# Kernel tuning notes

Hardware: AMD Instinct MI355X
Metric: run time of the kernel (lower is better)

## Reference

```python
"""Two consecutive layers of a hybrid autoregressive decoder, one inference step serving a prompt group and a sample group with the same weights.

Layer i uses token mixer (i mod 2): layer 0 = Griffin recurrent block (width-4 causal depthwise conv + RG-LRU), layer 1 = sliding-window (128) grouped-query attention with learned per-head sinks and ALiBi. Each mixer branch is widened Mamba-style: its input projection also emits a SiLU gate path that multiplies the branch output before the output projection, so a layer is a single pre-RMSNorm mixer sub-layer with a plain residual add. After it, the per-layer input embedding p[i] is projected to D_MODEL, multiplied by sigmoid(RMSNorm(h) @ W_gate) and added to the residual. A final RMSNorm ends the trunk.

Inputs:
  x_prompt (BATCH, SEQ, D_MODEL), positions 0..SEQ-1
  x_sample (DEC_BATCH, DEC_SEQ, D_MODEL), positions PAST_LEN..PAST_LEN+DEC_SEQ-1
  p_prompt (DEPTH, BATCH, SEQ, 256), p_sample (DEPTH, DEC_BATCH, DEC_SEQ, 256)
  state_lru_h (N_A, DEC_BATCH, D_RNN): RG-LRU hidden state after position PAST_LEN-1
  state_conv (N_A, DEC_BATCH, CONV_W-1, D_RNN): conv-input rows of positions PAST_LEN-3..PAST_LEN-1
  cache_k, cache_v (N_B, DEC_BATCH, WINDOW, N_KV, HEAD_DIM): keys / values of positions PAST_LEN-WINDOW..PAST_LEN-1, in position order
  then the weights.
Returns the tuple
  (y_prompt (BATCH, SEQ, D_MODEL), y_sample (DEC_BATCH, DEC_SEQ, D_MODEL),
   new_lru_h_prompt (N_A, BATCH, D_RNN), new_conv_prompt (N_A, BATCH, CONV_W-1, D_RNN),
   new_k_prompt (N_B, BATCH, WINDOW, N_KV, HEAD_DIM), new_v_prompt (N_B, BATCH, WINDOW, N_KV, HEAD_DIM),
   new_lru_h_sample (N_A, DEC_BATCH, D_RNN), new_conv_sample (N_A, DEC_BATCH, CONV_W-1, D_RNN),
   new_k_sample (N_B, DEC_BATCH, WINDOW, N_KV, HEAD_DIM), new_v_sample (N_B, DEC_BATCH, WINDOW, N_KV, HEAD_DIM)).
"""
import jax
import jax.numpy as jnp
from jax import lax

D_MODEL = 1024
BATCH = 2
SEQ = 8192
DEPTH = 2
DEC_BATCH = 128
DEC_SEQ = 4

N_MIXERS = 2
N_A = (DEPTH + 1) // 2
N_B = DEPTH // 2
D_PLE = 256
EPS = 1e-6
D_RNN = D_MODEL
N_LRU_BLOCKS = 8
LRU_BLOCK = D_RNN // N_LRU_BLOCKS
CONV_W = 4
LRU_C = 8.0
HEAD_DIM = 64
N_HEADS = D_MODEL // HEAD_DIM
N_KV = N_HEADS // 4
GROUP = N_HEADS // N_KV
Q_W = N_HEADS * HEAD_DIM
KV_W = N_KV * HEAD_DIM
D_ATT = Q_W
WINDOW = 128
BLOCK = 128
ALIBI_MAX = 8.0
NEG_INF = -1e30


def _rmsnorm(x, g):
    xf = x.astype(jnp.float32)
    xf = xf * lax.rsqrt(jnp.mean(xf * xf, axis=-1, keepdims=True) + EPS)
    return (xf * g.astype(jnp.float32)).astype(x.dtype)


def _alibi_slopes():
    return jnp.exp2(-ALIBI_MAX * jnp.arange(1, N_HEADS + 1, dtype=jnp.float32) / N_HEADS)


def _causal_conv(x, prev, w, b):
    T = x.shape[1]
    xp = jnp.concatenate([prev.astype(x.dtype), x], axis=1)
    y = b
    for k in range(CONV_W):
        y = y + xp[:, k:k + T] * w[k]
    return y, xp[:, -(CONV_W - 1):]


def _block_diag(x, w, b):
    xb = x.reshape(x.shape[:-1] + (N_LRU_BLOCKS, LRU_BLOCK))
    return jnp.einsum('...nc,ncd->...nd', xb, w).reshape(x.shape) + b


def _rg_lru(xc, h0, wr, br, wi, bi, lam):
    xf = xc.astype(jnp.float32)
    r = jax.nn.sigmoid(_block_diag(xf, wr.astype(jnp.float32), br.astype(jnp.float32)))
    i = jax.nn.sigmoid(_block_diag(xf, wi.astype(jnp.float32), bi.astype(jnp.float32)))
    log_a = -LRU_C * r * jax.nn.softplus(-lam.astype(jnp.float32))
    a = jnp.exp(log_a)
    b = jnp.sqrt(-jnp.expm1(2.0 * log_a)) * (i * xf)
    b = b.at[:, 0].add(a[:, 0] * h0.astype(jnp.float32))

    def combine(left, right):
        return left[0] * right[0], right[0] * left[1] + right[1]

    _, h = lax.associative_scan(combine, (a, b), axis=1)
    return h, h[:, -1]


def _mixer_a(u, h0, conv_prev, w_in, cw, cb, wr, br, wi, bi, lam, w_out):
    xg = u @ w_in
    xb, gate = xg[..., :D_RNN], xg[..., D_RNN:]
    xc, conv_new = _causal_conv(xb, conv_prev, cw, cb)
    h, h_last = _rg_lru(xc, h0, wr, br, wi, bi, lam)
    y = (h.astype(u.dtype) * jax.nn.silu(gate)) @ w_out
    return y, h_last, conv_new


def _sink_attention(q, k, v, dist, valid, sinks, slopes):
    s = jnp.einsum('...qkgd,...skd->...kgqs', q.astype(jnp.float32), k.astype(jnp.float32)) * (HEAD_DIM ** -0.5)
    s = s - slopes[:, :, None, None] * dist.astype(jnp.float32)
    s = jnp.where(valid, s, NEG_INF)
    sink_col = jnp.broadcast_to(sinks.astype(jnp.float32)[:, :, None, None], s.shape[:-1] + (1,))
    p = jax.nn.softmax(jnp.concatenate([s, sink_col], axis=-1), axis=-1)[..., :-1]
    return jnp.einsum('...kgqs,...skd->...qkgd', p, v.astype(jnp.float32))


def _mixer_b(u, kbuf, vbuf, w_in, sinks, w_out):
    Bn, T, _ = u.shape
    proj = u @ w_in
    q = proj[..., :Q_W].reshape(Bn, T, N_KV, GROUP, HEAD_DIM)
    k = proj[..., Q_W:Q_W + KV_W].reshape(Bn, T, N_KV, HEAD_DIM)
    v = proj[..., Q_W + KV_W:Q_W + 2 * KV_W].reshape(Bn, T, N_KV, HEAD_DIM)
    gate = proj[..., Q_W + 2 * KV_W:]
    sink = sinks.reshape(N_KV, GROUP)
    slopes = _alibi_slopes().reshape(N_KV, GROUP)
    if kbuf is None:
        nb = T // BLOCK
        qb = q.reshape(Bn, nb, BLOCK, N_KV, GROUP, HEAD_DIM)
        kb = k.reshape(Bn, nb, BLOCK, N_KV, HEAD_DIM)
        vb = v.reshape(Bn, nb, BLOCK, N_KV, HEAD_DIM)

        def band(xb):
            prev = jnp.concatenate([jnp.zeros_like(xb[:, :1]), xb[:, :-1]], axis=1)
            return jnp.concatenate([prev, xb], axis=2)

        qi = jnp.arange(BLOCK)[:, None]
        si = jnp.arange(2 * BLOCK)[None, :]
        dist = BLOCK + qi - si
        blk = jnp.arange(nb)[:, None, None]
        valid = (dist >= 0) & (dist < WINDOW) & ((blk - 1) * BLOCK + si >= 0)
        o = _sink_attention(qb, band(kb), band(vb), dist, valid[:, None, None], sink, slopes)
        new_k, new_v = k[:, -WINDOW:], v[:, -WINDOW:]
    else:
        W = kbuf.shape[1]
        k_all = jnp.concatenate([kbuf.astype(k.dtype), k], axis=1)
        v_all = jnp.concatenate([vbuf.astype(v.dtype), v], axis=1)
        qi = jnp.arange(T)[:, None]
        si = jnp.arange(W + T)[None, :]
        dist = W + qi - si
        valid = (dist >= 0) & (dist < WINDOW)
        o = _sink_attention(q, k_all, v_all, dist, valid, sink, slopes)
        new_k, new_v = k_all[:, -WINDOW:], v_all[:, -WINDOW:]
    o = o.reshape(Bn, T, Q_W).astype(u.dtype)
    return (o * jax.nn.silu(gate)) @ w_out, new_k, new_v


def _trunk(x, p, lru_h, conv_st, kc, vc, weights):
    (norm_g, final_norm_g, ple_norm_g, w_ple_gate, w_ple_proj, w_in_a, conv_w_a, conv_b_a,
     w_rgate, b_rgate, w_igate, b_igate, lru_lambda, w_out_a, w_in_b, sinks, w_out_b) = weights
    Bn = x.shape[0]
    new_h, new_conv, new_k, new_v = [], [], [], []
    h = x
    for i in range(DEPTH):
        j = i // N_MIXERS
        u = _rmsnorm(h, norm_g[i])
        if i % N_MIXERS == 0:
            h0 = jnp.zeros((Bn, D_RNN), jnp.float32) if lru_h is None else lru_h[j]
            cprev = jnp.zeros((Bn, CONV_W - 1, D_RNN), x.dtype) if conv_st is None else conv_st[j]
            y, hl, cn = _mixer_a(u, h0, cprev, w_in_a[j], conv_w_a[j], conv_b_a[j], w_rgate[j], b_rgate[j],
                                 w_igate[j], b_igate[j], lru_lambda[j], w_out_a[j])
            new_h.append(hl)
            new_conv.append(cn)
        else:
            y, nk, nv = _mixer_b(u, None if kc is None else kc[j], None if vc is None else vc[j],
                                 w_in_b[j], sinks[j], w_out_b[j])
            new_k.append(nk)
            new_v.append(nv)
        h = h + y
        gate = jax.nn.sigmoid((_rmsnorm(h, ple_norm_g[i]) @ w_ple_gate[i]).astype(jnp.float32)).astype(h.dtype)
        h = h + gate * (p[i] @ w_ple_proj[i])
    return (_rmsnorm(h, final_norm_g), jnp.stack(new_h), jnp.stack(new_conv), jnp.stack(new_k), jnp.stack(new_v))


def setup_inputs(seed: int = 0) -> dict:
    key = jax.random.key(seed)
    ks = jax.random.split(key, 26)

    def nrm(k, shape, scale):
        return jax.random.normal(k, shape, jnp.float32) * scale

    a0 = jax.random.uniform(ks[20], (N_A, D_RNN), jnp.float32, 0.9, 0.999)
    s0 = a0 ** (1.0 / LRU_C)
    return {
        'x_prompt': nrm(ks[0], (BATCH, SEQ, D_MODEL), 1.0),
        'x_sample': nrm(ks[1], (DEC_BATCH, DEC_SEQ, D_MODEL), 1.0),
        'p_prompt': nrm(ks[2], (DEPTH, BATCH, SEQ, D_PLE), 1.0),
        'p_sample': nrm(ks[3], (DEPTH, DEC_BATCH, DEC_SEQ, D_PLE), 1.0),
        'state_lru_h': nrm(ks[4], (N_A, DEC_BATCH, D_RNN), 0.5),
        'state_conv': nrm(ks[5], (N_A, DEC_BATCH, CONV_W - 1, D_RNN), 1.0),
        'cache_k': nrm(ks[6], (N_B, DEC_BATCH, WINDOW, N_KV, HEAD_DIM), 1.0),
        'cache_v': nrm(ks[7], (N_B, DEC_BATCH, WINDOW, N_KV, HEAD_DIM), 1.0),
        'norm_g': 1.0 + nrm(ks[8], (DEPTH, D_MODEL), 0.02),
        'final_norm_g': 1.0 + nrm(ks[9], (D_MODEL,), 0.02),
        'ple_norm_g': 1.0 + nrm(ks[10], (DEPTH, D_MODEL), 0.02),
        'w_ple_gate': nrm(ks[11], (DEPTH, D_MODEL, D_MODEL), D_MODEL ** -0.5),
        'w_ple_proj': nrm(ks[12], (DEPTH, D_PLE, D_MODEL), D_PLE ** -0.5),
        'w_in_a': nrm(ks[13], (N_A, D_MODEL, 2 * D_RNN), D_MODEL ** -0.5),
        'conv_w_a': nrm(ks[14], (N_A, CONV_W, D_RNN), CONV_W ** -0.5),
        'conv_b_a': nrm(ks[15], (N_A, D_RNN), 0.01),
        'w_rgate': nrm(ks[16], (N_A, N_LRU_BLOCKS, LRU_BLOCK, LRU_BLOCK), LRU_BLOCK ** -0.5),
        'b_rgate': nrm(ks[17], (N_A, D_RNN), 0.01),
        'w_igate': nrm(ks[18], (N_A, N_LRU_BLOCKS, LRU_BLOCK, LRU_BLOCK), LRU_BLOCK ** -0.5),
        'b_igate': nrm(ks[19], (N_A, D_RNN), 0.01),
        'lru_lambda': jnp.log(s0) - jnp.log1p(-s0),
        'w_out_a': nrm(ks[21], (N_A, D_RNN, D_MODEL), D_RNN ** -0.5),
        'w_in_b': nrm(ks[22], (N_B, D_MODEL, Q_W + 2 * KV_W + D_ATT), D_MODEL ** -0.5),
        'sinks': nrm(ks[23], (N_B, N_HEADS), 0.5),
        'w_out_b': nrm(ks[24], (N_B, D_ATT, D_MODEL), D_ATT ** -0.5),
    }


def reference(x_prompt, x_sample, p_prompt, p_sample, state_lru_h, state_conv, cache_k, cache_v,
              norm_g, final_norm_g, ple_norm_g, w_ple_gate, w_ple_proj, w_in_a, conv_w_a, conv_b_a,
              w_rgate, b_rgate, w_igate, b_igate, lru_lambda, w_out_a, w_in_b, sinks, w_out_b):
    weights = (norm_g, final_norm_g, ple_norm_g, w_ple_gate, w_ple_proj, w_in_a, conv_w_a, conv_b_a,
               w_rgate, b_rgate, w_igate, b_igate, lru_lambda, w_out_a, w_in_b, sinks, w_out_b)
    y_prompt, h_p, conv_p, k_p, v_p = _trunk(x_prompt, p_prompt, None, None, None, None, weights)
    y_sample, h_s, conv_s, k_s, v_s = _trunk(x_sample, p_sample, state_lru_h, state_conv, cache_k, cache_v, weights)
    return (y_prompt, y_sample, h_p, conv_p, k_p, v_p, h_s, conv_s, k_s, v_s)
```

## Files before the change

kernel.hip:

```cpp
#include <hip/hip_runtime.h>
#include <hip/hip_cooperative_groups.h>
#include <cstdio>
#include <cstdint>
namespace cg = cooperative_groups;
namespace pg8 {
#define PG8_LAS __attribute__((address_space(3)))
typedef unsigned short bf16_t;
typedef short bf16x8 __attribute__((ext_vector_type(8)));
typedef float f32x4 __attribute__((ext_vector_type(4)));
typedef unsigned u32x4 __attribute__((ext_vector_type(4)));
constexpr int BM = 256, BK = 64, HALF = 128, HTB = HALF * BK * 2  , STAGE_BYTES = 8 * HTB, NXCD = 8, WGM = 8;

__host__ __device__ __forceinline__ int lds_byte(int r, int c) { const int st = (r >> 4) * 2 + (c >> 5), rr = r & 15, cc = c & 31, ob = rr * 64 + cc * 2; return st * 1024 + (ob ^ (((ob >> 9) & 1) << 5)); }
__host__ __device__ __forceinline__ void stage_rc(int b, int& R, int& C) { const int st = b / 1024, sb = b % 1024, swz = sb ^ (((sb >> 9) & 1) << 5); R = (st >> 1) * 16 + swz / 64; C = (st & 1) * 32 + (swz % 64) / 2; }
__host__ __device__ __forceinline__ int perm32(int rho) { const int n = rho >> 4, i = rho & 15; return 8 * (i >> 2) + 4 * n + (i & 3); }

struct Unit { int pm, pn; };
struct Gemm { const bf16_t* A; const bf16_t* Bt; int M, N, K; };

struct StaticOrder {
    int nM, nN, nwg, G, c;
    __host__ __device__ void init(int M, int N, int G_, int c_) { nM = M / BM; nN = N / BM; nwg = nM * nN; G = G_; c = c_; }
    __host__ __device__ bool next(int i, Unit& u) const {
        const long L = (long)i * G + c; if (L >= nwg) return false;
// ... 319 lines not shown
}

struct Args { const float* in[25]; float* out; unsigned char* ws; int ph_lo, ph_hi; };
enum { I_XP = 0, I_XS, I_PP, I_PS, I_LRUH, I_CONVST, I_CK, I_CV, I_NORMG, I_FNORMG, I_PLENG, I_WPG, I_WPP, I_WINA, I_CONVW, I_CONVB, I_WR, I_BR, I_WI, I_BI, I_LAM, I_WOA, I_WINB, I_SINKS, I_WOB };

__device__ __forceinline__ float wave_sum(float v) {
#pragma unroll
    for (int o = 1; o < 64; o <<= 1) v += __shfl_xor(v, o);
    return v;
}

__device__ __forceinline__ void p0_transpose_item(const float* W, int K, int N, bf16* WT, const float* g, float* scr, int item, int lane) {
    const int nblk = N / 32, kb = item / nblk, nb = item % nblk, k0 = 64 * kb, n0 = 32 * nb;
    float wv[32];
#pragma unroll
    for (int i = 0; i < 32; ++i) wv[i] = W[(size_t)(k0 + 2 * i + (lane >> 5)) * N + n0 + (lane & 31)];
#pragma unroll
    for (int i = 0; i < 32; ++i) { const int kk = 2 * i + (lane >> 5); float v = wv[i]; if (g) v *= g[k0 + kk]; scr[kk * 33 + (lane & 31)] = v; }
    LDS_WAIT();
    const int c = lane & 7;
#pragma unroll
    for (int j = 0; j < 4; ++j) { const int n = (lane >> 3) + 8 * j; const float* s = scr + (8 * c) * 33 + n;
        u32x4 o; o.x = pk2(s[0 * 33], s[1 * 33]); o.y = pk2(s[2 * 33], s[3 * 33]); o.z = pk2(s[4 * 33], s[5 * 33]); o.w = pk2(s[6 * 33], s[7 * 33]);
        *(u32x4*)(WT + (size_t)(n0 + n) * K + k0 + 8 * c) = o; }
    LDS_WAIT();
}

__device__ __forceinline__ void p0_prologue(const Args& a, unsigned char* lds, int tid, int lane, int wave, int bx, int G) {
    unsigned char* ws = a.ws;
    float* scr = (float*)(lds + wave * 16384);
    const int gw = bx * 8 + wave, NGW = G * 8;
    constexpr int I0 = 1024, I1 = 512, I2 = 512, I3 = 128, I4 = 512, I5 = 128, I6 = 1280, I7 = 512, I8 = 64, I9 = 64;
    constexpr int NITEMS = I0 + I1 + I2 + I3 + I4 + I5 + I6 + I7 + I8 + I9;
    for (int it = gw; it < NITEMS; it += NGW) {
        int r = it;
        if (r < I0) { p0_transpose_item(a.in[I_WINA], 1024, 2048, (bf16*)(ws + WS_W1), a.in[I_NORMG], scr, r, lane); continue; } r -= I0;
        if (r < I1) { p0_transpose_item(a.in[I_WOA], 1024, 1024, (bf16*)(ws + WS_WOA), nullptr, scr, r, lane); continue; } r -= I1;
        if (r < I2) { p0_transpose_item(a.in[I_WPG], 1024, 1024, (bf16*)(ws + WS_WPG0), a.in[I_PLENG], scr, r, lane); continue; } r -= I2;
        if (r < I3) { p0_transpose_item(a.in[I_WPP], 256, 1024, (bf16*)(ws + WS_WPP0), nullptr, scr, r, lane); continue; } r -= I3;
        if (r < I4) { p0_transpose_item(a.in[I_WPG] + 1024 * 1024, 1024, 1024, (bf16*)(ws + WS_WPG1), a.in[I_PLENG] + 1024, scr, r, lane); continue; } r -= I4;
        if (r < I5) { p0_transpose_item(a.in[I_WPP] + 256 * 1024, 256, 1024, (bf16*)(ws + WS_WPP1), nullptr, scr, r, lane); continue; } r -= I5;
        if (r < I6) { p0_transpose_item(a.in[I_WINB], 1024, 2560, (bf16*)(ws + WS_WINB), a.in[I_NORMG] + 1024, scr, r, lane); continue; } r -= I6;
        if (r < I7) { p0_transpose_item(a.in[I_WOB], 1024, 1024, (bf16*)(ws + WS_WOB), nullptr, scr, r, lane); continue; } r -= I7;
        if (r < I8) { const int blk = r >> 3; p0_transpose_item(a.in[I_WR] + blk * 16384, 128, 128, (bf16*)(ws + WS_WR) + blk * 16384, nullptr, scr, r & 7, lane); continue; } r -= I8;
        { const int blk = r >> 3; p0_transpose_item(a.in[I_WI] + blk * 16384, 128, 128, (bf16*)(ws + WS_WI) + blk * 16384, nullptr, scr, r & 7, lane); }
    }
    float* SS = (float*)(ws + WS_SS); bf16* XA = (bf16*)(ws + WS_SA);
    for (int m0 = 2 * gw; m0 < MT; m0 += 2 * NGW) {
        f32x4 v[2][4]; float sv[2];
#pragma unroll
        for (int rr = 0; rr < 2; ++rr) { const int m = m0 + rr; const float* xrow = m < MP ? a.in[I_XP] + (size_t)m * 1024 : a.in[I_XS] + (size_t)(m - MP) * 1024; const f32x4* xr = (const f32x4*)xrow + lane;
#pragma unroll
            for (int j = 0; j < 4; ++j) v[rr][j] = xr[64 * j]; }
#pragma unroll
        for (int rr = 0; rr < 2; ++rr) { float s = 0.f;
#pragma unroll
            for (int j = 0; j < 4; ++j) s += (v[rr][j].x * v[rr][j].x + v[rr][j].y * v[rr][j].y) + (v[rr][j].z * v[rr][j].z + v[rr][j].w * v[rr][j].w);
            sv[rr] = wave_sum(s); }
#pragma unroll
        for (int rr = 0; rr < 2; ++rr) { const int m = m0 + rr; u32x2* o8 = (u32x2*)(XA + (size_t)m * 1024) + lane;
#pragma unroll
            for (int j = 0; j < 4; ++j) { u32x2 w; w.x = pk2(v[rr][j].x, v[rr][j].y); w.y = pk2(v[rr][j].z, v[rr][j].w); o8[64 * j] = w; }
            if (lane == 0) { SS[m] = sv[rr]; SS[MT + m] = 0.f; SS[2 * MT + m] = 0.f; SS[3 * MT + m] = 0.f; SS[4 * MT + m] = 0.f; } }
    }
    bf16* PB = (bf16*)(ws + WS_PB);
    const int gt = bx * 512 + tid, NT = G * 512;
    for (int e0 = gt; e0 < 2 * MT * 32; e0 += 2 * NT) {
        f32x4 v0[2], v1[2]; bool ok[2]; size_t dst[2];
#pragma unroll
        for (int k = 0; k < 2; ++k) { const int e = e0 + k * NT; ok[k] = e < 2 * MT * 32; const int ee = ok[k] ? e : e0;
            const int l = ee / (MT * 32), rem = ee % (MT * 32), row = rem >> 5, q = rem & 31;
            const float* src = row < MP ? a.in[I_PP] + ((size_t)l * MP + row) * 256 + q * 8 : a.in[I_PS] + ((size_t)l * MS + (row - MP)) * 256 + q * 8;
            v0[k] = *(const f32x4*)src; v1[k] = *(const f32x4*)(src + 4); dst[k] = ((size_t)l * MT + row) * 256 + q * 8; }
#pragma unroll
        for (int k = 0; k < 2; ++k) if (ok[k]) { u32x4 w; w.x = pk2(v0[k].x, v0[k].y); w.y = pk2(v0[k].z, v0[k].w); w.z = pk2(v1[k].x, v1[k].y); w.w = pk2(v1[k].z, v1[k].w); *(u32x4*)(PB + dst[k]) = w; }
    }
}

constexpr int L_AB = 0, L_XC = 65536, L_XCB = 98304, L_SEG = 115712, XCBS = 136;
struct LruP { const bf16* XBR; const bf16* GS; bf16* HG; const bf16* WRt; const bf16* WIt; const float* convw; const float* convb; const float* br; const float* bi; const float* lam;
              const float* lruh; const float* convst; float* SUM; float* hp; float* hs; };

struct LruConsts { float w0, w1, w2, w3, cbv, brv, biv, sp8; };
__device__ __forceinline__ void lru_gates_r(const bf16* XCB, const float* XC, float (&avr)[16], float (&bvr)[16], const bf16x8 (&wrf)[8], const bf16x8 (&wif)[8], const float brv, const float biv, const float sp8, int rb, int cbk, int jl, int hi) {
    f32x16 aR = {}, aI = {};
#pragma unroll
    for (int ks = 0; ks < 8; ++ks) { const bf16x8 af = *(const bf16x8*)(XCB + (32 * rb + jl) * XCBS + 16 * ks + 8 * hi);
        aR = __builtin_amdgcn_mfma_f32_32x32x16_bf16(af, wrf[ks], aR, 0, 0, 0); aI = __builtin_amdgcn_mfma_f32_32x32x16_bf16(af, wif[ks], aI, 0, 0, 0); }
    typedef float f32x2 __attribute__((ext_vector_type(2)));
#pragma unroll
    for (int r = 0; r < 16; r += 2) {
        const int i = 32 * rb + crow(r, hi), j = 32 * cbk + jl; const f32x2 xc = {XC[i * 128 + j], XC[(i + 1) * 128 + j]};
        const f32x2 zr = ((f32x2){aR[r], aR[r + 1]} + brv) * -LOG2E, zi = ((f32x2){aI[r], aI[r + 1]} + biv) * -LOG2E;
        f32x2 ea, eb; ea.x = __builtin_amdgcn_exp2f(fminf(zr.x, 60.f)); ea.y = __builtin_amdgcn_exp2f(fminf(zr.y, 60.f)); eb.x = __builtin_amdgcn_exp2f(fminf(zi.x, 60.f)); eb.y = __builtin_amdgcn_exp2f(fminf(zi.y, 60.f));
        ea = ea + 1.0f; eb = eb + 1.0f; const f32x2 den = ea * eb; f32x2 inv; inv.x = __builtin_amdgcn_rcpf(den.x); inv.y = __builtin_amdgcn_rcpf(den.y);
        const f32x2 rr = eb * inv, ii = ea * inv, la = rr * -sp8, le = la * LOG2E; f32x2 av; av.x = __builtin_amdgcn_exp2f(le.x); av.y = __builtin_amdgcn_exp2f(le.y);
        const f32x2 x2 = la * 2.0f; const f32x2 ser = -x2 * (x2 * (x2 * (x2 * 0.041666668f + 0.16666667f) + 0.5f) + 1.0f), big = 1.0f - av * av;
        f32x2 om; om.x = x2.x > -0.05f ? ser.x : big.x; om.y = x2.y > -0.05f ? ser.y : big.y;
        f32x2 sq; sq.x = __builtin_amdgcn_sqrtf(om.x); sq.y = __builtin_amdgcn_sqrtf(om.y);
        const f32x2 bb = sq * (ii * xc);
        avr[r] = av.x; avr[r + 1] = av.y; bvr[r] = bb.x; bvr[r + 1] = bb.y; }
}
__device__ __forceinline__ void lru_gates(const bf16* XCB, const float* XC, float* A_, float* B_, const bf16x8 (&wrf)[8], const bf16x8 (&wif)[8], const float brv, const float biv, const float sp8, int rb, int cbk, int jl, int hi) {
    float avr[16], bvr[16]; lru_gates_r(XCB, XC, avr, bvr, wrf, wif, brv, biv, sp8, rb, cbk, jl, hi);
#pragma unroll
    for (int r = 0; r < 16; ++r) { const int i = 32 * rb + crow(r, hi), j = 32 * cbk + jl; A_[i * 128 + j] = avr[r]; B_[i * 128 + j] = bvr[r]; }
}
__device__ __forceinline__ void lru_out(const float* B_, bf16* HG, const u32x4 (&gv)[2], size_t row0, int n, int tid) {
#pragma unroll
    for (int k = 0; k < 2; ++k) { const int e = tid + 512 * k, rw = e >> 4, q = e & 15; const f32x4 h0 = *(const f32x4*)(B_ + rw * 128 + q * 8), h1 = *(const f32x4*)(B_ + rw * 128 + q * 8 + 4);
        u32x4 w; w.x = pk2(h0.x * bflo(gv[k].x), h0.y * bfhi(gv[k].x)); w.y = pk2(h0.z * bflo(gv[k].y), h0.w * bfhi(gv[k].y));
        w.z = pk2(h1.x * bflo(gv[k].z), h1.y * bfhi(gv[k].z)); w.w = pk2(h1.z * bflo(gv[k].w), h1.w * bfhi(gv[k].w));
        *(u32x4*)(HG + (row0 + rw) * 1024 + n * 128 + q * 8) = w; }
}
#define LRU_SETUP() \
    float* A_ = (float*)(lds + L_AB); float* B_ = A_ + 64 * 128; float* XC = (float*)(lds + L_XC); bf16* XCB = (bf16*)(lds + L_XCB); float* SEGP = (float*)(lds + L_SEG); float* SEGH = SEGP + 512; \
    const int ch = tid & 127, seg = tid >> 7, c = n * 128 + ch; \
    const int cbk = wave & 3, rb = wave >> 2, jl = lane & 31, hi = lane >> 5, cgc = n * 128 + 32 * cbk + jl; \
    LruConsts K; K.w0 = P.convw[c]; K.w1 = P.convw[1024 + c]; K.w2 = P.convw[2048 + c]; K.w3 = P.convw[3072 + c]; K.cbv = P.convb[c]; \
    K.brv = P.br[cgc]; K.biv = P.bi[cgc]; K.sp8 = 8.0f * log1pf(__expf(-P.lam[cgc])); \
    bf16x8 wrf[8], wif[8]; \
    _Pragma("unroll") for (int ks = 0; ks < 8; ++ks) { const size_t o = ((size_t)(n * 128 + 32 * cbk + jl)) * 128 + 16 * ks + 8 * hi; wrf[ks] = *(const bf16x8*)(P.WRt + o); wif[ks] = *(const bf16x8*)(P.WIt + o); }

__device__ __forceinline__ void lru_prompt(const LruP& P, float* HLAST, bf16* HL, bf16* PC, unsigned char* lds, int tid, int lane, int wave, int b, int cI, int n) {
    LRU_SETUP();
    float Hrun = 0.f, Prun = 1.f;
    unsigned short xr[19];
    const bf16* xcol = P.XBR + (size_t)b * SEQ * 1024 + c;
#define LOADX(scn) do { const int tb_ = cI * 512 + (scn) * 64 + seg * 16 - 3; _Pragma("unroll") for (int i_ = 0; i_ < 19; ++i_) { const int t_ = tb_ + i_; const unsigned short v_ = xcol[(size_t)(t_ < 0 ? 0 : t_) * 1024]; xr[i_] = t_ < 0 ? (unsigned short)0 : v_; } } while (0)
    LOADX(0);
    for (int sc = 0; sc < 8; ++sc) {
        const size_t row0 = (size_t)b * SEQ + cI * 512 + sc * 64;
#pragma unroll
        for (int i = 0; i < 16; ++i) { const int jj = seg * 16 + i;
            const float xc = (((K.cbv + bf2f(xr[i]) * K.w0) + bf2f(xr[i + 1]) * K.w1) + bf2f(xr[i + 2]) * K.w2) + bf2f(xr[i + 3]) * K.w3;
            XC[jj * 128 + ch] = xc; XCB[jj * XCBS + ch] = (bf16)(pk2(xc, 0.f) & 0xffffu); }
        if (sc < 7) LOADX(sc + 1);
        u32x4 gv[2];
#pragma unroll
        for (int k = 0; k < 2; ++k) { const int e = tid + 512 * k, rw = e >> 4, q = e & 15; gv[k] = *(const u32x4*)(P.GS + (row0 + rw) * 1024 + n * 128 + q * 8); }
        __syncthreads();
        float av[16], bv[16];
        lru_gates_r(XCB, XC, av, bv, wrf, wif, K.brv, K.biv, K.sp8, rb, cbk, jl, hi);
        float gP[4], gH[4], qP[4], qH[4];
#pragma unroll
        for (int g = 0; g < 4; ++g) { float Hh = bv[4 * g], Pp = av[4 * g];
#pragma unroll
            for (int k = 1; k < 4; ++k) { Hh = av[4 * g + k] * Hh + bv[4 * g + k]; Pp *= av[4 * g + k]; }
            gP[g] = Pp; gH[g] = Hh; }
#pragma unroll
        for (int g = 0; g < 4; ++g) { qP[g] = __shfl_xor(gP[g], 32); qH[g] = __shfl_xor(gH[g], 32); }
        { float bP = 1.f, bH = 0.f;
#pragma unroll
          for (int g = 0; g < 4; ++g) { const float P0 = hi ? qP[g] : gP[g], H0 = hi ? qH[g] : gH[g], P1 = hi ? gP[g] : qP[g], H1 = hi ? gH[g] : qH[g];
              bH = P0 * bH + H0; bP *= P0; bH = P1 * bH + H1; bP *= P1; }
          if (hi == 0) { SEGP[rb * 128 + 32 * cbk + jl] = bP; SEGH[rb * 128 + 32 * cbk + jl] = bH; } }
        __syncthreads();
        { const int j = 32 * cbk + jl; const float P0b = SEGP[j], H0b = SEGH[j], P1b = SEGP[128 + j], H1b = SEGH[128 + j];
          float cur = rb ? P0b * Hrun + H0b : Hrun, pc = rb ? Prun * P0b : Prun;
          Hrun = P1b * (P0b * Hrun + H0b) + H1b; Prun = Prun * P0b * P1b;
#pragma unroll
          for (int g = 0; g < 4; ++g) { const float preP = hi ? qP[g] : 1.f, preH = hi ? qH[g] : 0.f, postP = hi ? 1.f : qP[g], postH = hi ? 0.f : qH[g];
              cur = preP * cur + preH; pc *= preP;
#pragma unroll
              for (int k = 0; k < 4; ++k) { const int r = 4 * g + k; cur = av[r] * cur + bv[r]; pc *= av[r]; bv[r] = cur; av[r] = pc; }
              cur = postP * cur + postH; pc *= postP; }
#pragma unroll
          for (int r = 0; r < 16; ++r) { const int i = 32 * rb + crow(r, hi); B_[i * 128 + j] = bv[r]; A_[i * 128 + j] = av[r]; }
          if (cI == 15 && sc == 7 && rb == 1 && hi == 1) { float* hl = HLAST + (size_t)(b * 1024 + n * 128 + j) * 2; hl[0] = bv[15]; hl[1] = av[15]; } }
        __syncthreads();
#pragma unroll
        for (int k = 0; k < 2; ++k) { const int e = tid + 512 * k, rw = e >> 4, q = e & 15; const size_t o = (row0 + rw) * 1024 + n * 128 + q * 8;
            const f32x4 h0 = *(const f32x4*)(B_ + rw * 128 + q * 8), h1 = *(const f32x4*)(B_ + rw * 128 + q * 8 + 4), p0 = *(const f32x4*)(A_ + rw * 128 + q * 8), p1 = *(const f32x4*)(A_ + rw * 128 + q * 8 + 4);
            const f32x4 g0 = {bflo(gv[k].x), bfhi(gv[k].x), bflo(gv[k].y), bfhi(gv[k].y)}, g1 = {bflo(gv[k].z), bfhi(gv[k].z), bflo(gv[k].w), bfhi(gv[k].w)};
            const f32x4 a0 = h0 * g0, a1 = h1 * g1, b0 = p0 * g0, b1 = p1 * g1;
            u32x4 w; w.x = pk2(a0.x, a0.y); w.y = pk2(a0.z, a0.w); w.z = pk2(a1.x, a1.y); w.w = pk2(a1.z, a1.w); *(u32x4*)(HL + o) = w;
            u32x4 v; v.x = pk2(b0.x, b0.y); v.y = pk2(b0.z, b0.w); v.z = pk2(b1.x, b1.y); v.w = pk2(b1.z, b1.w); *(u32x4*)(PC + o) = v; }
    }
#undef LOADX
    if (rb == 0 && hi == 0) { float* sp = P.SUM + ((size_t)(b * 16 + cI) * 1024 + n * 128 + 32 * cbk + jl) * 2; sp[0] = Prun; sp[1] = Hrun; }
    __syncthreads();
}
__device__ __forceinline__ void lru_fix(const LruP& P, const float* HLAST, bf16* HL, const bf16* PC, unsigned char* lds, int tid, int b, int cI, int n) {
    float* CAR = (float*)(lds + L_SEG);
    if (tid < 128) { const int c = n * 128 + tid; typedef float f32x2c __attribute__((ext_vector_type(2))); f32x2c sv[15]; float Hc = 0.f;
#pragma unroll
        for (int c2 = 0; c2 < 15; ++c2) { const int cc = c2 < cI ? c2 : 0; sv[c2] = *(const f32x2c*)(P.SUM + ((size_t)(b * 16 + cc) * 1024 + c) * 2); }
#pragma unroll
        for (int c2 = 0; c2 < 15; ++c2) if (c2 < cI) Hc = sv[c2].x * Hc + sv[c2].y;
        CAR[tid] = Hc;
        if (cI == 15) { const float* hl = HLAST + (size_t)(b * 1024 + c) * 2; P.hp[b * 1024 + c] = hl[0] + hl[1] * Hc; } }
    __syncthreads();
    const int q = tid & 15, r0 = tid >> 4;
    const f32x4 c0 = *(const f32x4*)(CAR + q * 8), c1 = *(const f32x4*)(CAR + q * 8 + 4);
    const size_t base = ((size_t)b * SEQ + cI * 512 + r0) * 1024 + n * 128 + q * 8;
#pragma unroll 1
    for (int it = 0; it < 16; it += 8) {
        u32x4 hv[8], pv[8];
#pragma unroll
        for (int k = 0; k < 8; ++k) { const size_t o = base + (size_t)(it + k) * 32 * 1024; hv[k] = *(const u32x4*)(HL + o); pv[k] = *(const u32x4*)(PC + o); }
#pragma unroll
        for (int k = 0; k < 8; ++k) { const size_t o = base + (size_t)(it + k) * 32 * 1024;
            f32x4 h0 = {bflo(hv[k].x), bfhi(hv[k].x), bflo(hv[k].y), bfhi(hv[k].y)}, h1 = {bflo(hv[k].z), bfhi(hv[k].z), bflo(hv[k].w), bfhi(hv[k].w)};
            const f32x4 p0 = {bflo(pv[k].x), bfhi(pv[k].x), bflo(pv[k].y), bfhi(pv[k].y)}, p1 = {bflo(pv[k].z), bfhi(pv[k].z), bflo(pv[k].w), bfhi(pv[k].w)};
            h0 = h0 + p0 * c0; h1 = h1 + p1 * c1;
            u32x4 w; w.x = pk2(h0.x, h0.y); w.y = pk2(h0.z, h0.w); w.z = pk2(h1.x, h1.y); w.w = pk2(h1.z, h1.w);
            *(u32x4*)(HL + o) = w; }
    }
    __syncthreads();
}

__device__ __forceinline__ void lru_sample(const LruP& P, unsigned char* lds, int tid, int lane, int wave, int n, int su) {
    LRU_SETUP();
    float* XS = (float*)(lds + L_AB);
    const size_t row0 = (size_t)MP + su * 64;
    u32x4 gv[2];
#pragma unroll
    for (int k = 0; k < 2; ++k) { const int e = tid + 512 * k, rw = e >> 4, q = e & 15; gv[k] = *(const u32x4*)(P.GS + (row0 + rw) * 1024 + n * 128 + q * 8); }
    for (int e = tid; e < 112 * 16; e += 512) { const int xr = e >> 4, q = e & 15, sq = xr / 7, k = xr - sq * 7, bs = su * 16 + sq; f32x4 f0, f1;
        if (k < 3) { const float* s = P.convst + ((size_t)bs * 3 + k) * 1024 + n * 128 + q * 8; f0 = *(const f32x4*)s; f1 = *(const f32x4*)(s + 4); }
        else { const u32x4 v = *(const u32x4*)(P.XBR + ((size_t)MP + bs * 4 + (k - 3)) * 1024 + n * 128 + q * 8); f0 = (f32x4){bflo(v.x), bfhi(v.x), bflo(v.y), bfhi(v.y)}; f1 = (f32x4){bflo(v.z), bfhi(v.z), bflo(v.w), bfhi(v.w)}; }
        *(f32x4*)(XS + xr * 128 + q * 8) = f0; *(f32x4*)(XS + xr * 128 + q * 8 + 4) = f1; }
    float h0v[4];
#pragma unroll
    for (int sq = 0; sq < 4; ++sq) h0v[sq] = P.lruh[(size_t)(su * 16 + seg * 4 + sq) * 1024 + c];
    __syncthreads();
#pragma unroll 4
    for (int i = 0; i < 16; ++i) { const int jj = seg * 16 + i; const int xb = (jj >> 2) * 7 + (jj & 3);
        const float xc = (((K.cbv + XS[xb * 128 + ch] * K.w0) + XS[(xb + 1) * 128 + ch] * K.w1) + XS[(xb + 2) * 128 + ch] * K.w2) + XS[(xb + 3) * 128 + ch] * K.w3;
        XC[jj * 128 + ch] = xc; XCB[jj * XCBS + ch] = (bf16)(pk2(xc, 0.f) & 0xffffu); }
    __syncthreads();
    lru_gates(XCB, XC, A_, B_, wrf, wif, K.brv, K.biv, K.sp8, rb, cbk, jl, hi);
    __syncthreads();
#pragma unroll
    for (int sq = 0; sq < 4; ++sq) { float h = h0v[sq];
#pragma unroll
        for (int t = 0; t < 4; ++t) { const int jj = (seg * 4 + sq) * 4 + t; h = A_[jj * 128 + ch] * h + B_[jj * 128 + ch]; B_[jj * 128 + ch] = h; }
        P.hs[(size_t)(su * 16 + seg * 4 + sq) * 1024 + c] = h; }
    __syncthreads();
    lru_out(B_, P.HG, gv, row0, n, tid);
    __syncthreads();
}

constexpr int A_KT = 0, KTS = 72, A_VT = 36864, VTS = 260, A_WSF = 70144, A_STG = 72192, STGS = 68;
constexpr int VTS_S = 164, AS_SET = 44032, AS_VT = 23040, AS_WSF = 88064, AS_STG = 90112;
struct AttP { const bf16* QB; const bf16* KB; const bf16* VB; const bf16* GS; bf16* OG; const float* sinks; const float* ck; const float* cv; float* ks; float* vs; };
#define CFENCE() asm volatile("" ::: "memory")

template <bool SAMPLE, int VS>
__device__ __forceinline__ void attn_block(const AttP& P, const bf16* KT, const bf16* VT, float* wsf, float* stg, int lane, const bf16x8 (&qr)[4], int i0, int kpos0, int qd, float slope2, float sink2,
                                           size_t orow0, int hcol0) {
    const int jl = lane & 31, hi = lane >> 5;
    f32x16 S[5];
    const bf16* kp = KT + (i0 + jl) * KTS + 8 * hi;
#pragma unroll
    for (int kb = 0; kb < 5; ++kb) { S[kb] = (f32x16){};
#pragma unroll
        for (int d0 = 0; d0 < 4; ++d0) { const bf16x8 kf = *(const bf16x8*)(kp + kb * 32 * KTS + 16 * d0); S[kb] = __builtin_amdgcn_mfma_f32_32x32x16_bf16(kf, qr[d0], S[kb], 0, 0, 0); }
        CFENCE(); }
    float m = sink2; const float c1 = 0.125f * LOG2E;
    int dq = qd - 4 * hi, kq = kpos0 + 4 * hi; asm volatile("" : "+v"(dq), "+v"(kq));
#pragma unroll
    for (int kb = 0; kb < 5; ++kb)
#pragma unroll
        for (int r = 0; r < 16; ++r) { const int x = 32 * kb + (r & 3) + 8 * (r >> 2), dist = dq - x; const bool valid = ((unsigned)dist < 128u) && (kq + x >= 0);
            const float s = valid ? S[kb][r] * c1 - slope2 * (float)dist : -1e30f; S[kb][r] = s; m = fmaxf(m, s); }
    m = fmaxf(m, __shfl_xor(m, 32));
    float ls = 0.f;
#pragma unroll
    for (int kb = 0; kb < 5; ++kb)
#pragma unroll
        for (int r = 0; r < 16; ++r) { const float p = __builtin_amdgcn_exp2f(S[kb][r] - m); S[kb][r] = p; ls += p; }
    ls += __shfl_xor(ls, 32); ls += __builtin_amdgcn_exp2f(sink2 - m);
    if (hi == 0) wsf[jl] = ls;
    constexpr int NPC = SAMPLE ? 2 : 4;
    u32x4 gv[NPC]; unsigned oo[NPC];
#pragma unroll
    for (int k = 0; k < NPC; ++k) { const int pc = lane + 64 * k, jq = pc >> 3, c8 = pc & 7;
        oo[k] = (unsigned)(SAMPLE ? (orow0 + (jq & 3)) * 1024 + hcol0 + (jq >> 2) * 64 + c8 * 8 : (orow0 + jq) * 1024 + hcol0 + c8 * 8); gv[k] = *(const u32x4*)(P.GS + oo[k]); }
    f32x16 O[2]; O[0] = (f32x16){}; O[1] = (f32x16){};
    const bf16* vp0 = VT + jl * VS + i0 + 4 * hi;
#pragma unroll
    for (int kb = 0; kb < 5; ++kb) {
#pragma unroll
        for (int s2 = 0; s2 < 2; ++s2) {
            u32x4 pw; pw.x = pk2(S[kb][8 * s2 + 0], S[kb][8 * s2 + 1]); pw.y = pk2(S[kb][8 * s2 + 2], S[kb][8 * s2 + 3]); pw.z = pk2(S[kb][8 * s2 + 4], S[kb][8 * s2 + 5]); pw.w = pk2(S[kb][8 * s2 + 6], S[kb][8 * s2 + 7]);
            const bf16x8 pf = __builtin_bit_cast(bf16x8, pw);
#pragma unroll
            for (int db = 0; db < 2; ++db) { const bf16* vp = vp0 + 32 * db * VS + 32 * kb + 16 * s2;
// ... 183 lines not shown
#pragma unroll
        for (unsigned j = 0; j < 16; ++j) { const unsigned c = xb_ld(&bar[XB_XCNT(j)]); sum += c; cnt += (c > 0u) ? 1u : 0u; mine = (j == x) ? c : mine; }
        if (sum == G) break;
        __builtin_amdgcn_s_sleep(1);
        if ((++sp & 255u) == 0u) { if (xb_ld(&bar[XB_TMO])) break; if (sp > XB_SPIN_CAP) { atomicAdd(&bar[XB_TMO], 1u); break; } }
    }
    nloc = mine > 0u ? mine : 1u; nx = cnt > 0u ? cnt : 1u;
}

__device__ __forceinline__ void xcd_barrier(const XcdBarrier& b) {
    asm volatile("s_waitcnt vmcnt(0)" ::: "memory");
    __syncthreads();
    if (threadIdx.x == 0) {
        unsigned* bar = b.bar;
        __builtin_amdgcn_s_waitcnt(0);
        unsigned nloc = b.st[0], nx = b.st[1];
        if (nloc == 0u) { xcd_barrier_complete(bar, b.x, nloc, nx); b.st[0] = nloc; b.st[1] = nx; }
        const unsigned old = xb_add(&bar[XB_XSUB(b.x)], 1u);
        const unsigned gen = old / nloc;
        if (old + 1u == (gen + 1u) * nloc) {
            __builtin_amdgcn_fence(__ATOMIC_RELEASE, "agent");
            asm volatile("s_waitcnt vmcnt(0)" ::: "memory");
            const unsigned og = xb_add(&bar[XB_TOP], 1u);
            const unsigned tg = og / nx;
            if (og + 1u == (tg + 1u) * nx) xb_add(&bar[XB_TOPGEN], 1u);
            else XB_SPIN(xb_ld(&bar[XB_TOPGEN]) == tg, bar);
            __builtin_amdgcn_fence(__ATOMIC_ACQUIRE, "agent");
            xb_add(&bar[XB_XGEN(b.x)], 1u);
            asm volatile("s_waitcnt vmcnt(0)" ::: "memory");
        } else {
            XB_SPIN(xb_ld(&bar[XB_XGEN(b.x)]) == gen, bar);
            __builtin_amdgcn_fence(__ATOMIC_ACQUIRE, "agent");
            asm volatile("s_waitcnt vmcnt(0)" ::: "memory");
        }
    }
    __syncthreads();
}

#ifndef GSYNC_SEAM0
#define GSYNC_SEAM0 0
#endif
constexpr size_t WS_BAR = 2 * MiB, BAR_BYTES = 16384;
constexpr int MISC_OFF = LDS_BYTES - 128;
constexpr int NPH = 11;
__global__ void __launch_bounds__(512, 2) mk_fwd(Args a) {
    extern __shared__ __attribute__((aligned(16))) unsigned char lds[];
#define TIDS() int tid = threadIdx.x; asm volatile("" : "+v"(tid)); const int lane = tid & 63, wave = __builtin_amdgcn_readfirstlane(tid >> 6); (void)lane; (void)wave
    const int G = gridDim.x, bx = blockIdx.x;
    cg::grid_group grid = cg::this_grid();
    unsigned char* ws = a.ws;
    const int lo = a.ph_lo, hi = a.ph_hi;
#ifndef PH_MASK
#define PH_MASK 0x7ff
#endif
#define IN(k) (((PH_MASK >> (k)) & 1) && lo <= (k) && (k) < hi)
#ifndef REP_MASK
#define REP_MASK 0
#endif
#define REPLOOP(k) for (int rep = ((REP_MASK >> (k)) & 1) ? 0 : 1; rep < 2; ++rep)
#define SEAM(k) do { if (IN(k) && IN((k) + 1)) { if (GSYNC_SEAM0 && (k) == 0) grid.sync(); else xcd_barrier(bar); } } while (0)
    if (lo < 0) grid.sync();
    PG8_LAS unsigned char* glds = (PG8_LAS unsigned char*)lds;
    volatile LAS unsigned* MISC = (volatile LAS unsigned*)(glds + MISC_OFF);
    if (threadIdx.x < 32) MISC[threadIdx.x] = 0u;
    __syncthreads();
    XcdBarrier bar; bar.bar = (unsigned*)(ws + WS_BAR); bar.x = 0; bar.st = nullptr;
    if (hi - lo > 1) bar = xcd_barrier_post((unsigned*)(ws + WS_BAR), MISC);
    float* SS = (float*)(ws + WS_SS);
    bf16* SA = (bf16*)(ws + WS_SA); bf16* SB = (bf16*)(ws + WS_SB); bf16* SC = (bf16*)(ws + WS_SC); bf16* SD = (bf16*)(ws + WS_SD); bf16* SE = (bf16*)(ws + WS_SE); bf16* KBF = (bf16*)(ws + WS_KV); bf16* VBF = KBF + (size_t)MT * 256;
    bf16* PB = (bf16*)(ws + WS_PB);
    float* out = a.out; float* SSD = SS + 5 * MT; (void)SSD;

    if (IN(0)) { TIDS(); REPLOOP(0) p0_prologue(a, lds, tid, lane, wave, bx, G); }
    SEAM(0);
    if (IN(1)) REPLOOP(1) {
        { pg8::Gemm g{SA, (const bf16*)(ws + WS_W1), MP, 2048, 1024}; pg8::StaticOrder S; S.init(MP, 2048, G, bx);
          pg8::EpiInA E{SS, SB, SC, out + O_CONVP, out + O_CONVS};
          pg8::gemm_phase<pg8::EpiInA, pg8::StaticOrder, true, true>(glds, g, S, E); }
        { TIDS(); s_inA(lds, SA, (const bf16*)(ws + WS_W1), SS, SB, SC, out + O_CONVS, tid, wave, lane, bx, G); }
    }
    SEAM(1);
    LruP LP{SB, SC, SD, (const bf16*)(ws + WS_WR), (const bf16*)(ws + WS_WI), a.in[I_CONVW], a.in[I_CONVB], a.in[I_BR], a.in[I_BI], a.in[I_LAM], a.in[I_LRUH], a.in[I_CONVST],
            (float*)(ws + WS_SUM), out + O_HP, out + O_HS};
    float* HLAST = (float*)(ws + WS_SUM + 512 * 1024);
    if (IN(2)) {
        TIDS();
        REPLOOP(2) for (int u = bx; u < 256; u += G) { const int n = u & 7, cI = (u >> 3) & 15, b = u >> 7; lru_prompt(LP, HLAST, SD, SE, lds, tid, lane, wave, b, cI, n); }
    }
    SEAM(2);
    if (IN(3)) {
        TIDS();
        REPLOOP(3) for (int u = bx; u < 320; u += G) {
            if (u < 256) { const int n = u & 7, cI = (u >> 3) & 15, b = u >> 7; lru_fix(LP, HLAST, SD, SE, lds, tid, b, cI, n); }
            else { const int v = u - 256; lru_sample(LP, lds, tid, lane, wave, v & 7, v >> 3); }
        }
    }
    SEAM(3);
    if (IN(4)) REPLOOP(4) {
        { pg8::Gemm g{SD, (const bf16*)(ws + WS_WOA), MP, 1024, 1024}; pg8::StaticOrder S; S.init(MP, 1024, G, bx);
          pg8::EpiRes E{SA, SB, rep ? SS + MT : SSD};
          pg8::gemm_phase<pg8::EpiRes, pg8::StaticOrder, true, true>(glds, g, S, E); }
        { TIDS(); s_res(lds, SD, (const bf16*)(ws + WS_WOA), SA, SB, rep ? SS + MT : SSD, tid, wave, lane, bx, G); }
    }
    SEAM(4);
    if (IN(5)) REPLOOP(5) {
        { pg8::Gemm g{PB, (const bf16*)(ws + WS_WPP0), MP, 1024, 256}; pg8::StaticOrder S; S.init(MP, 1024, G, bx); pg8::EpiPP E{SC};
          pg8::gemm_phase<pg8::EpiPP, pg8::StaticOrder, true, true>(glds, g, S, E); }
        __syncthreads();
        { pg8::Gemm g{SB, (const bf16*)(ws + WS_WPG0), MP, 1024, 1024}; pg8::StaticOrder S; S.init(MP, 1024, G, bx); pg8::EpiPle E{SS + MT, SB, SC, SA, rep ? SS + 2 * MT : SSD};
          pg8::gemm_phase<pg8::EpiPle, pg8::StaticOrder, true, true>(glds, g, S, E); }
        { TIDS(); s_ple(lds, PB, (const bf16*)(ws + WS_WPP0), SB, (const bf16*)(ws + WS_WPG0), SS + MT, SA, rep ? SS + 2 * MT : SSD, tid, wave, lane, bx, G); }
    }
    SEAM(5);
    if (IN(6)) REPLOOP(6) {
        { pg8::Gemm g{SA, (const bf16*)(ws + WS_WINB), MT, 2560, 1024}; pg8::StaticOrder S; S.init(MT, 2560, G, bx);
          pg8::EpiInB E{SS + 2 * MT, SB, KBF, VBF, SC, out + O_KP, out + O_VP, out + O_KS, out + O_VS};
          pg8::gemm_phase<pg8::EpiInB, pg8::StaticOrder, true, true>(glds, g, S, E); }
        __syncthreads();
        { const int nbig = (MT / 256) * 10, first = nbig - (nbig / G) * G;
          pg8::Gemm g{PB + (size_t)MT * 256, (const bf16*)(ws + WS_WPP1), MP, 1024, 256}; pg8::SubsetOrder S{4, 256, G - first, bx >= first ? bx - first : -1}; pg8::EpiPP E{SE};
          pg8::gemm_phase<pg8::EpiPP, pg8::SubsetOrder, true, true>(glds, g, S, E); }
    }
    SEAM(6);
    if (IN(7)) {
        TIDS();
        AttP AP{SB, KBF, VBF, SC, SD, a.in[I_SINKS], a.in[I_CK], a.in[I_CV], out + O_KS, out + O_VS};
        REPLOOP(7) attn_phase(AP, lds, tid, lane, wave, bx, G);
    }
    SEAM(7);
    if (IN(8)) REPLOOP(8) {
        { pg8::Gemm g{SD, (const bf16*)(ws + WS_WOB), MP, 1024, 1024}; pg8::StaticOrder S; S.init(MP, 1024, G, bx);
          pg8::EpiRes E{SA, SB, rep ? SS + 3 * MT : SSD};
          pg8::gemm_phase<pg8::EpiRes, pg8::StaticOrder, true, true>(glds, g, S, E); }
        { TIDS(); s_res(lds, SD, (const bf16*)(ws + WS_WOB), SA, SB, rep ? SS + 3 * MT : SSD, tid, wave, lane, bx, G); }
    }
    SEAM(8);
    if (IN(9)) REPLOOP(9) {
        { pg8::Gemm g{SB, (const bf16*)(ws + WS_WPG1), MP, 1024, 1024}; pg8::StaticOrder S; S.init(MP, 1024, G, bx); pg8::EpiPle E{SS + 3 * MT, SB, SE, SA, rep ? SS + 4 * MT : SSD};
          pg8::gemm_phase<pg8::EpiPle, pg8::StaticOrder, true, true>(glds, g, S, E); }
        { TIDS(); s_ple(lds, PB + (size_t)MT * 256, (const bf16*)(ws + WS_WPP1), SB, (const bf16*)(ws + WS_WPG1), SS + 3 * MT, SA, rep ? SS + 4 * MT : SSD, tid, wave, lane, bx, G); }
    }
    SEAM(9);
    if (IN(10)) { TIDS(); REPLOOP(10) final_norm(out + O_Y, SA, SS + 4 * MT, a.in[I_FNORMG], lane, wave, bx, G); }
#undef IN
#undef SEAM
}

#ifndef MK_N_LAUNCHES
#define MK_N_LAUNCHES 1
#endif
extern "C" void kernel_launch(void* const* d_in, const int* in_sizes, int n_in, void* d_out, int out_size, void* d_ws, size_t ws_size, hipStream_t stream) {
    static int grid = 0;
    if (grid == 0) {
        if (n_in != 25 || (size_t)out_size != O_END || ws_size < WS_END) { fprintf(stderr, "kernel_launch: unexpected shapes (n_in %d, out %d, ws %zu)\n", n_in, out_size, ws_size); grid = -1; return; }
        int dev = 0, cus = 0, per_cu = 0;
        if (hipGetDevice(&dev) != hipSuccess || hipDeviceGetAttribute(&cus, hipDeviceAttributeMultiprocessorCount, dev) != hipSuccess) { grid = -1; return; }
        if (hipFuncSetAttribute((const void*)mk_fwd, hipFuncAttributeMaxDynamicSharedMemorySize, LDS_BYTES) != hipSuccess) { fprintf(stderr, "kernel_launch: hipFuncSetAttribute failed\n"); grid = -1; return; }
        if (hipOccupancyMaxActiveBlocksPerMultiprocessor(&per_cu, (const void*)mk_fwd, 512, LDS_BYTES) != hipSuccess || per_cu < 1) { fprintf(stderr, "kernel_launch: occupancy query says %d\n", per_cu); per_cu = 1; }
        (void)hipGetLastError();
        grid = cus * (per_cu > 1 ? 1 : per_cu);
    }
    if (grid < 0) return;
    Args a{};
    for (int i = 0; i < 25; ++i) a.in[i] = (const float*)d_in[i];
    a.out = (float*)d_out; a.ws = (unsigned char*)d_ws;
    if (MK_N_LAUNCHES == 1) {
        if (hipMemsetAsync((char*)d_ws + WS_BAR, 0, BAR_BYTES, stream) != hipSuccess) { fprintf(stderr, "kernel_launch: memset failed\n"); return; }
        a.ph_lo = 0; a.ph_hi = NPH;
        void* args[] = {&a};
        hipError_t e = hipLaunchCooperativeKernel((const void*)mk_fwd, dim3(grid), dim3(512), args, LDS_BYTES, stream);
        if (e != hipSuccess) fprintf(stderr, "cooperative launch failed: %s (grid %d)\n", hipGetErrorString(e), grid);
    } else {
        for (int p = 0; p < NPH; ++p) { a.ph_lo = p; a.ph_hi = p + 1; hipLaunchKernelGGL(mk_fwd, dim3(grid), dim3(512), LDS_BYTES, stream, a); }
    }
}
```

Baseline: 652.8 us.

## Move LRU output gating into fix pass and drop fp32 conv staging

```diff
diff --git a/kernel.hip b/kernel.hip
--- a/kernel.hip
+++ b/kernel.hip
@@ -425,6 +425,7 @@
               const float* lruh; const float* convst; float* SUM; float* hp; float* hs; };
 
 struct LruConsts { float w0, w1, w2, w3, cbv, brv, biv, sp8; };
+template <bool XC_BF>
 __device__ __forceinline__ void lru_gates_r(const bf16* XCB, const float* XC, float (&avr)[16], float (&bvr)[16], const bf16x8 (&wrf)[8], const bf16x8 (&wif)[8], const float brv, const float biv, const float sp8, int rb, int cbk, int jl, int hi) {
     f32x16 aR = {}, aI = {};
 #pragma unroll
@@ -433,7 +434,7 @@
     typedef float f32x2 __attribute__((ext_vector_type(2)));
 #pragma unroll
     for (int r = 0; r < 16; r += 2) {
-        const int i = 32 * rb + crow(r, hi), j = 32 * cbk + jl; const f32x2 xc = {XC[i * 128 + j], XC[(i + 1) * 128 + j]};
+        const int i = 32 * rb + crow(r, hi), j = 32 * cbk + jl; const f32x2 xc = XC_BF ? (f32x2){bf2f(XCB[i * XCBS + j]), bf2f(XCB[(i + 1) * XCBS + j])} : (f32x2){XC[i * 128 + j], XC[(i + 1) * 128 + j]};
         const f32x2 zr = ((f32x2){aR[r], aR[r + 1]} + brv) * -LOG2E, zi = ((f32x2){aI[r], aI[r + 1]} + biv) * -LOG2E;
         f32x2 ea, eb; ea.x = __builtin_amdgcn_exp2f(fminf(zr.x, 60.f)); ea.y = __builtin_amdgcn_exp2f(fminf(zr.y, 60.f)); eb.x = __builtin_amdgcn_exp2f(fminf(zi.x, 60.f)); eb.y = __builtin_amdgcn_exp2f(fminf(zi.y, 60.f));
         ea = ea + 1.0f; eb = eb + 1.0f; const f32x2 den = ea * eb; f32x2 inv; inv.x = __builtin_amdgcn_rcpf(den.x); inv.y = __builtin_amdgcn_rcpf(den.y);
@@ -445,7 +446,7 @@
         avr[r] = av.x; avr[r + 1] = av.y; bvr[r] = bb.x; bvr[r + 1] = bb.y; }
 }
 __device__ __forceinline__ void lru_gates(const bf16* XCB, const float* XC, float* A_, float* B_, const bf16x8 (&wrf)[8], const bf16x8 (&wif)[8], const float brv, const float biv, const float sp8, int rb, int cbk, int jl, int hi) {
-    float avr[16], bvr[16]; lru_gates_r(XCB, XC, avr, bvr, wrf, wif, brv, biv, sp8, rb, cbk, jl, hi);
+    float avr[16], bvr[16]; lru_gates_r<false>(XCB, XC, avr, bvr, wrf, wif, brv, biv, sp8, rb, cbk, jl, hi);
 #pragma unroll
     for (int r = 0; r < 16; ++r) { const int i = 32 * rb + crow(r, hi), j = 32 * cbk + jl; A_[i * 128 + j] = avr[r]; B_[i * 128 + j] = bvr[r]; }
 }
@@ -465,7 +466,7 @@
     bf16x8 wrf[8], wif[8]; \
     _Pragma("unroll") for (int ks = 0; ks < 8; ++ks) { const size_t o = ((size_t)(n * 128 + 32 * cbk + jl)) * 128 + 16 * ks + 8 * hi; wrf[ks] = *(const bf16x8*)(P.WRt + o); wif[ks] = *(const bf16x8*)(P.WIt + o); }
 
-__device__ __forceinline__ void lru_prompt(const LruP& P, float* HLAST, bf16* HL, bf16* PC, unsigned char* lds, int tid, int lane, int wave, int b, int cI, int n) {
+__device__ __forceinline__ void lru_prompt(const LruP& P, bf16* HL, bf16* PC, unsigned char* lds, int tid, int lane, int wave, int b, int cI, int n) {
     LRU_SETUP();
     float Hrun = 0.f, Prun = 1.f;
     unsigned short xr[19];
@@ -477,14 +478,11 @@
 #pragma unroll
         for (int i = 0; i < 16; ++i) { const int jj = seg * 16 + i;
             const float xc = (((K.cbv + bf2f(xr[i]) * K.w0) + bf2f(xr[i + 1]) * K.w1) + bf2f(xr[i + 2]) * K.w2) + bf2f(xr[i + 3]) * K.w3;
-            XC[jj * 128 + ch] = xc; XCB[jj * XCBS + ch] = (bf16)(pk2(xc, 0.f) & 0xffffu); }
+            XCB[jj * XCBS + ch] = (bf16)(pk2(xc, 0.f) & 0xffffu); }
         if (sc < 7) LOADX(sc + 1);
-        u32x4 gv[2];
-#pragma unroll
-        for (int k = 0; k < 2; ++k) { const int e = tid + 512 * k, rw = e >> 4, q = e & 15; gv[k] = *(const u32x4*)(P.GS + (row0 + rw) * 1024 + n * 128 + q * 8); }
         __syncthreads();
         float av[16], bv[16];
-        lru_gates_r(XCB, XC, av, bv, wrf, wif, K.brv, K.biv, K.sp8, rb, cbk, jl, hi);
+        lru_gates_r<true>(XCB, XC, av, bv, wrf, wif, K.brv, K.biv, K.sp8, rb, cbk, jl, hi);
         float gP[4], gH[4], qP[4], qH[4];
 #pragma unroll
         for (int g = 0; g < 4; ++g) { float Hh = bv[4 * g], Pp = av[4 * g];
@@ -510,44 +508,43 @@
               cur = postP * cur + postH; pc *= postP; }
 #pragma unroll
           for (int r = 0; r < 16; ++r) { const int i = 32 * rb + crow(r, hi); B_[i * 128 + j] = bv[r]; A_[i * 128 + j] = av[r]; }
-          if (cI == 15 && sc == 7 && rb == 1 && hi == 1) { float* hl = HLAST + (size_t)(b * 1024 + n * 128 + j) * 2; hl[0] = bv[15]; hl[1] = av[15]; } }
+          if (cI == 15 && sc == 7 && rb == 1 && hi == 1) P.hp[b * 1024 + n * 128 + j] = bv[15]; }
         __syncthreads();
 #pragma unroll
         for (int k = 0; k < 2; ++k) { const int e = tid + 512 * k, rw = e >> 4, q = e & 15; const size_t o = (row0 + rw) * 1024 + n * 128 + q * 8;
             const f32x4 h0 = *(const f32x4*)(B_ + rw * 128 + q * 8), h1 = *(const f32x4*)(B_ + rw * 128 + q * 8 + 4), p0 = *(const f32x4*)(A_ + rw * 128 + q * 8), p1 = *(const f32x4*)(A_ + rw * 128 + q * 8 + 4);
-            const f32x4 g0 = {bflo(gv[k].x), bfhi(gv[k].x), bflo(gv[k].y), bfhi(gv[k].y)}, g1 = {bflo(gv[k].z), bfhi(gv[k].z), bflo(gv[k].w), bfhi(gv[k].w)};
-            const f32x4 a0 = h0 * g0, a1 = h1 * g1, b0 = p0 * g0, b1 = p1 * g1;
-            u32x4 w; w.x = pk2(a0.x, a0.y); w.y = pk2(a0.z, a0.w); w.z = pk2(a1.x, a1.y); w.w = pk2(a1.z, a1.w); *(u32x4*)(HL + o) = w;
-            u32x4 v; v.x = pk2(b0.x, b0.y); v.y = pk2(b0.z, b0.w); v.z = pk2(b1.x, b1.y); v.w = pk2(b1.z, b1.w); *(u32x4*)(PC + o) = v; }
+            u32x4 w; w.x = pk2(h0.x, h0.y); w.y = pk2(h0.z, h0.w); w.z = pk2(h1.x, h1.y); w.w = pk2(h1.z, h1.w); *(u32x4*)(HL + o) = w;
+            u32x4 v; v.x = pk2(p0.x, p0.y); v.y = pk2(p0.z, p0.w); v.z = pk2(p1.x, p1.y); v.w = pk2(p1.z, p1.w); *(u32x4*)(PC + o) = v; }
     }
 #undef LOADX
     if (rb == 0 && hi == 0) { float* sp = P.SUM + ((size_t)(b * 16 + cI) * 1024 + n * 128 + 32 * cbk + jl) * 2; sp[0] = Prun; sp[1] = Hrun; }
     __syncthreads();
 }
-__device__ __forceinline__ void lru_fix(const LruP& P, const float* HLAST, bf16* HL, const bf16* PC, unsigned char* lds, int tid, int b, int cI, int n) {
+__device__ __forceinline__ void lru_fix(const LruP& P, bf16* HL, const bf16* PC, unsigned char* lds, int tid, int b, int cI, int n) {
     float* CAR = (float*)(lds + L_SEG);
     if (tid < 128) { const int c = n * 128 + tid; typedef float f32x2c __attribute__((ext_vector_type(2))); f32x2c sv[15]; float Hc = 0.f;
 #pragma unroll
         for (int c2 = 0; c2 < 15; ++c2) { const int cc = c2 < cI ? c2 : 0; sv[c2] = *(const f32x2c*)(P.SUM + ((size_t)(b * 16 + cc) * 1024 + c) * 2); }
 #pragma unroll
         for (int c2 = 0; c2 < 15; ++c2) if (c2 < cI) Hc = sv[c2].x * Hc + sv[c2].y;
-        CAR[tid] = Hc;
-        if (cI == 15) { const float* hl = HLAST + (size_t)(b * 1024 + c) * 2; P.hp[b * 1024 + c] = hl[0] + hl[1] * Hc; } }
+        CAR[tid] = Hc; }
     __syncthreads();
     const int q = tid & 15, r0 = tid >> 4;
     const f32x4 c0 = *(const f32x4*)(CAR + q * 8), c1 = *(const f32x4*)(CAR + q * 8 + 4);
     const size_t base = ((size_t)b * SEQ + cI * 512 + r0) * 1024 + n * 128 + q * 8;
 #pragma unroll 1
     for (int it = 0; it < 16; it += 8) {
-        u32x4 hv[8], pv[8];
-#pragma unroll
-        for (int k = 0; k < 8; ++k) { const size_t o = base + (size_t)(it + k) * 32 * 1024; hv[k] = *(const u32x4*)(HL + o); pv[k] = *(const u32x4*)(PC + o); }
+        u32x4 hv[8], pv[8], gv[8];
+#pragma unroll
+        for (int k = 0; k < 8; ++k) { const size_t o = base + (size_t)(it + k) * 32 * 1024; hv[k] = *(const u32x4*)(HL + o); pv[k] = *(const u32x4*)(PC + o); gv[k] = *(const u32x4*)(P.GS + o); }
 #pragma unroll
         for (int k = 0; k < 8; ++k) { const size_t o = base + (size_t)(it + k) * 32 * 1024;
             f32x4 h0 = {bflo(hv[k].x), bfhi(hv[k].x), bflo(hv[k].y), bfhi(hv[k].y)}, h1 = {bflo(hv[k].z), bfhi(hv[k].z), bflo(hv[k].w), bfhi(hv[k].w)};
             const f32x4 p0 = {bflo(pv[k].x), bfhi(pv[k].x), bflo(pv[k].y), bfhi(pv[k].y)}, p1 = {bflo(pv[k].z), bfhi(pv[k].z), bflo(pv[k].w), bfhi(pv[k].w)};
             h0 = h0 + p0 * c0; h1 = h1 + p1 * c1;
-            u32x4 w; w.x = pk2(h0.x, h0.y); w.y = pk2(h0.z, h0.w); w.z = pk2(h1.x, h1.y); w.w = pk2(h1.z, h1.w);
+            if (cI == 15 && it + k == 15 && r0 == 31) { float* hp = P.hp + b * 1024 + n * 128 + q * 8; *(f32x4*)hp = h0; *(f32x4*)(hp + 4) = h1; }
+            u32x4 w; w.x = pk2(h0.x * bflo(gv[k].x), h0.y * bfhi(gv[k].x)); w.y = pk2(h0.z * bflo(gv[k].y), h0.w * bfhi(gv[k].y));
+            w.z = pk2(h1.x * bflo(gv[k].z), h1.y * bfhi(gv[k].z)); w.w = pk2(h1.z * bflo(gv[k].w), h1.w * bfhi(gv[k].w));
             *(u32x4*)(HL + o) = w; }
     }
     __syncthreads();
@@ -897,16 +894,15 @@
     SEAM(1);
     LruP LP{SB, SC, SD, (const bf16*)(ws + WS_WR), (const bf16*)(ws + WS_WI), a.in[I_CONVW], a.in[I_CONVB], a.in[I_BR], a.in[I_BI], a.in[I_LAM], a.in[I_LRUH], a.in[I_CONVST],
             (float*)(ws + WS_SUM), out + O_HP, out + O_HS};
-    float* HLAST = (float*)(ws + WS_SUM + 512 * 1024);
     if (IN(2)) {
         TIDS();
-        REPLOOP(2) for (int u = bx; u < 256; u += G) { const int n = u & 7, cI = (u >> 3) & 15, b = u >> 7; lru_prompt(LP, HLAST, SD, SE, lds, tid, lane, wave, b, cI, n); }
+        REPLOOP(2) for (int u = bx; u < 256; u += G) { const int n = u & 7, cI = (u >> 3) & 15, b = u >> 7; lru_prompt(LP, SD, SE, lds, tid, lane, wave, b, cI, n); }
     }
     SEAM(2);
     if (IN(3)) {
         TIDS();
         REPLOOP(3) for (int u = bx; u < 320; u += G) {
-            if (u < 256) { const int n = u & 7, cI = (u >> 3) & 15, b = u >> 7; lru_fix(LP, HLAST, SD, SE, lds, tid, b, cI, n); }
+            if (u < 256) { const int n = u & 7, cI = (u >> 3) & 15, b = u >> 7; lru_fix(LP, SD, SE, lds, tid, b, cI, n); }
             else { const int v = u - 256; lru_sample(LP, lds, tid, lane, wave, v & 7, v >> 3); }
         }
     }
```

New measurement: 652.0 us. About the same (-0.1%).
